# Kernel tuning notes

Hardware: AMD Instinct MI355X
Metric: run time of the kernel (lower is better)

The kernel has to match this reference:

```python
"""One inference step (DEPTH layers) of a hybrid chunk-causal streaming encoder.

Layer (Hymba-style parallel head groups inside a Conformer macaron block):
  x = x + 1/2 * SwiGLU_1(RMSNorm(x))
  h = RMSNorm(x); z = h @ w_in            (single combined input projection)
      z -> [conv value | conv gate | q | k | v]
      conv group : GLU -> causal depthwise conv (31) -> LayerNorm(channels) -> swish
      attn group : GQA 8q/2kv heads, QK RMS-norm, partial rotary (first 16 of 64 dims),
                   chunk-window mask (own chunk + 2 previous chunks), learned per-head sinks
  x = x + concat(conv_out, attn_out) @ w_out   (single output projection)
  x = x + 1/2 * SwiGLU_2(RMSNorm(x))

Inputs:
  x_prompt    (BATCH, SEQ, D_MODEL)          first frames of new streams, positions 0..SEQ-1
  x_sample    (DEC_BATCH, DEC_SEQ, D_MODEL)  next frames, positions PAST_LEN..PAST_LEN+DEC_SEQ-1
  state_conv  (DEPTH, DEC_BATCH, CONV_WIDTH-1, CONV_CH)     last 30 GLU rows per stream
  cache_k_win (DEPTH, DEC_BATCH, WINDOW, N_KV_HEADS, HEAD_DIM) last 128 keys (normed, rotated)
  cache_v_win (DEPTH, DEC_BATCH, WINDOW, N_KV_HEADS, HEAD_DIM) last 128 values
  weights with a leading DEPTH axis.
Outputs (tuple):
  y_prompt          (BATCH, SEQ, D_MODEL)
  y_sample          (DEC_BATCH, DEC_SEQ, D_MODEL)
  conv_state_prompt (DEPTH, BATCH, CONV_WIDTH-1, CONV_CH)
  k_win_prompt      (DEPTH, BATCH, WINDOW, N_KV_HEADS, HEAD_DIM)
  v_win_prompt      (DEPTH, BATCH, WINDOW, N_KV_HEADS, HEAD_DIM)
  conv_state_sample (DEPTH, DEC_BATCH, CONV_WIDTH-1, CONV_CH)
  k_win_sample      (DEPTH, DEC_BATCH, WINDOW, N_KV_HEADS, HEAD_DIM)
  v_win_sample      (DEPTH, DEC_BATCH, WINDOW, N_KV_HEADS, HEAD_DIM)
"""
import jax, jax.numpy as jnp
from jax import lax

D_MODEL = 1024
BATCH = 4
SEQ = 8192
DEPTH = 1
DEC_BATCH = 32
DEC_SEQ = 16
PAST_LEN = 4096

CHUNK = 64
CONV_CH = 512
CONV_WIDTH = 31
N_HEADS = 8
N_KV_HEADS = 2
HEAD_DIM = 64
Q_PER_KV = N_HEADS // N_KV_HEADS
ATTN_WIDTH = N_HEADS * HEAD_DIM
KV_WIDTH = N_KV_HEADS * HEAD_DIM
MIX_WIDTH = CONV_CH + ATTN_WIDTH
IN_COLS = 2 * CONV_CH + ATTN_WIDTH + 2 * KV_WIDTH
SPLITS = [CONV_CH, 2 * CONV_CH, 2 * CONV_CH + ATTN_WIDTH, 2 * CONV_CH + ATTN_WIDTH + KV_WIDTH]
WINDOW = 128
WINDOW_CHUNKS = WINDOW // CHUNK
ROPE_DIM = HEAD_DIM // 4
ROPE_THETA = 500000.0
D_FF = 2816
EPS = 1e-6


def rms_norm(x, g):
    xf = x.astype(jnp.float32)
    y = xf * lax.rsqrt(jnp.mean(xf * xf, axis=-1, keepdims=True) + EPS)
    return (y * g.astype(jnp.float32)).astype(x.dtype)


def layer_norm(x, g, b):
    xf = x.astype(jnp.float32)
    mu = jnp.mean(xf, axis=-1, keepdims=True)
    xc = xf - mu
    y = xc * lax.rsqrt(jnp.mean(xc * xc, axis=-1, keepdims=True) + EPS)
    return (y * g.astype(jnp.float32) + b.astype(jnp.float32)).astype(x.dtype)


def swiglu_ffn(x, g, w_up, w_down):
    a, b = jnp.split(rms_norm(x, g) @ w_up, 2, axis=-1)
    return (jax.nn.silu(a) * b) @ w_down


def partial_rope(x, pos):
    half = ROPE_DIM // 2
    inv = jnp.power(jnp.float32(ROPE_THETA), -jnp.arange(half, dtype=jnp.float32) / half)
    ang = pos.astype(jnp.float32)[:, None] * inv[None, :]
    cos = jnp.cos(ang)[:, None, :]
    sin = jnp.sin(ang)[:, None, :]
    xf = x.astype(jnp.float32)
    x1, x2 = xf[..., :half], xf[..., half:ROPE_DIM]
    out = jnp.concatenate([x1 * cos - x2 * sin, x2 * cos + x1 * sin, xf[..., ROPE_DIM:]], axis=-1)
    return out.astype(x.dtype)


def sink_attend(q, k, v, key_valid, sinks):
    s = jnp.einsum('bnqhgd,bnkhd->bnhgqk', q, k, preferred_element_type=jnp.float32) * (HEAD_DIM ** -0.5)
    if key_valid is not None:
        s = jnp.where(key_valid[None, :, None, None, None, :], s, -jnp.inf)
    sink = jnp.broadcast_to(sinks.astype(jnp.float32).reshape(1, 1, N_KV_HEADS, Q_PER_KV, 1, 1), s.shape[:-1] + (1,))
    p = jax.nn.softmax(jnp.concatenate([s, sink], axis=-1), axis=-1)[..., :-1]
    return jnp.einsum('bnhgqk,bnkhd->bnqhgd', p.astype(v.dtype), v)


def banded_window_attention(q, k, v, sinks):
    B, T = q.shape[:2]
    n_c = T // CHUNK
    qb = q.reshape(B, n_c, CHUNK, N_KV_HEADS, Q_PER_KV, HEAD_DIM)

    def band(t):
        tc = t.reshape(B, n_c, CHUNK, N_KV_HEADS, HEAD_DIM)
        tp = jnp.pad(tc, ((0, 0), (WINDOW_CHUNKS, 0), (0, 0), (0, 0), (0, 0)))
        return jnp.concatenate([tp[:, j:j + n_c] for j in range(WINDOW_CHUNKS + 1)], axis=2)

    kb, vb = band(k), band(v)
    key_chunk = jnp.arange(n_c)[:, None] - WINDOW_CHUNKS + jnp.arange(WINDOW_CHUNKS + 1)[None, :]
    valid = jnp.repeat(key_chunk >= 0, CHUNK, axis=1)
    o = sink_attend(qb, kb, vb, valid, sinks)
    return o.reshape(B, T, ATTN_WIDTH)


def conv_tail(u_hist, w_dw, b_dw, g_cn, b_cn):
    y = lax.conv_general_dilated(u_hist, w_dw[:, None, :], window_strides=(1,), padding='VALID',
                                 dimension_numbers=('NWC', 'WIO', 'NWC'), feature_group_count=CONV_CH)
    return jax.nn.silu(layer_norm(y + b_dw, g_cn, b_cn))


def encoder_layer(x, pos, conv_prev, k_prev, v_prev, g_ff1, w_ff1_in, w_ff1_out, g_mix, w_in, g_q, g_k,
                  sinks, w_dw, b_dw, g_cn, b_cn, w_out, g_ff2, w_ff2_in, w_ff2_out):
    B, T, _ = x.shape
    x = x + 0.5 * swiglu_ffn(x, g_ff1, w_ff1_in, w_ff1_out)
    z = rms_norm(x, g_mix) @ w_in
    cv, cg, q, k, v = jnp.split(z, SPLITS, axis=-1)
    u = cv * jax.nn.sigmoid(cg)
    if conv_prev is None:
        conv_prev = jnp.zeros((B, CONV_WIDTH - 1, CONV_CH), u.dtype)
    u_hist = jnp.concatenate([conv_prev, u], axis=1)
    c_out = conv_tail(u_hist, w_dw, b_dw, g_cn, b_cn)
    new_conv = u_hist[:, -(CONV_WIDTH - 1):]
    q = partial_rope(rms_norm(q.reshape(B, T, N_HEADS, HEAD_DIM), g_q), pos)
    k = partial_rope(rms_norm(k.reshape(B, T, N_KV_HEADS, HEAD_DIM), g_k), pos)
    v = v.reshape(B, T, N_KV_HEADS, HEAD_DIM)
    if k_prev is None:
        a_out = banded_window_attention(q, k, v, sinks)
        k_all, v_all = k, v
    else:
        k_all = jnp.concatenate([k_prev, k], axis=1)
        v_all = jnp.concatenate([v_prev, v], axis=1)
        qs = q.reshape(B, 1, T, N_KV_HEADS, Q_PER_KV, HEAD_DIM)
        a_out = sink_attend(qs, k_all[:, None], v_all[:, None], None, sinks).reshape(B, T, ATTN_WIDTH)
    x = x + jnp.concatenate([c_out, a_out], axis=-1) @ w_out
    x = x + 0.5 * swiglu_ffn(x, g_ff2, w_ff2_in, w_ff2_out)
    return x, new_conv, k_all[:, -WINDOW:], v_all[:, -WINDOW:]


def setup_inputs(seed: int = 0) -> dict:
    key = jax.random.key(seed)
    ks = jax.random.split(key, 24)
    f32 = jnp.float32
    nrm = lambda k, shape, s: jax.random.normal(k, shape, f32) * s
    L = DEPTH
    return {
        "x_prompt": nrm(ks[0], (BATCH, SEQ, D_MODEL), 1.0),
        "x_sample": nrm(ks[1], (DEC_BATCH, DEC_SEQ, D_MODEL), 1.0),
        "state_conv": nrm(ks[2], (L, DEC_BATCH, CONV_WIDTH - 1, CONV_CH), 0.5),
        "cache_k_win": nrm(ks[3], (L, DEC_BATCH, WINDOW, N_KV_HEADS, HEAD_DIM), 1.0),
        "cache_v_win": nrm(ks[4], (L, DEC_BATCH, WINDOW, N_KV_HEADS, HEAD_DIM), 1.0),
        "g_ff1": 1.0 + nrm(ks[5], (L, D_MODEL), 0.02),
        "w_ff1_in": nrm(ks[6], (L, D_MODEL, 2 * D_FF), D_MODEL ** -0.5),
        "w_ff1_out": nrm(ks[7], (L, D_FF, D_MODEL), D_FF ** -0.5),
        "g_mix": 1.0 + nrm(ks[8], (L, D_MODEL), 0.02),
        "w_in": nrm(ks[9], (L, D_MODEL, IN_COLS), D_MODEL ** -0.5),
        "g_q": 1.0 + nrm(ks[10], (L, HEAD_DIM), 0.02),
        "g_k": 1.0 + nrm(ks[11], (L, HEAD_DIM), 0.02),
        "sinks": nrm(ks[12], (L, N_HEADS), 0.5),
        "w_dw": nrm(ks[13], (L, CONV_WIDTH, CONV_CH), CONV_WIDTH ** -0.5),
        "b_dw": nrm(ks[14], (L, CONV_CH), 0.02),
        "g_cn": 1.0 + nrm(ks[15], (L, CONV_CH), 0.02),
        "b_cn": nrm(ks[16], (L, CONV_CH), 0.02),
        "w_out": nrm(ks[17], (L, MIX_WIDTH, D_MODEL), MIX_WIDTH ** -0.5),
        "g_ff2": 1.0 + nrm(ks[18], (L, D_MODEL), 0.02),
        "w_ff2_in": nrm(ks[19], (L, D_MODEL, 2 * D_FF), D_MODEL ** -0.5),
        "w_ff2_out": nrm(ks[20], (L, D_FF, D_MODEL), D_FF ** -0.5),
    }


def reference(x_prompt, x_sample, state_conv, cache_k_win, cache_v_win, g_ff1, w_ff1_in, w_ff1_out,
              g_mix, w_in, g_q, g_k, sinks, w_dw, b_dw, g_cn, b_cn, w_out, g_ff2, w_ff2_in, w_ff2_out):
    pos_p = jnp.arange(x_prompt.shape[1], dtype=jnp.int32)
    pos_s = PAST_LEN + jnp.arange(x_sample.shape[1], dtype=jnp.int32)
    hp, hs = x_prompt, x_sample
    cp_l, kp_l, vp_l, cs_l, kss_l, vs_l = [], [], [], [], [], []
    for l in range(DEPTH):
        w = (g_ff1[l], w_ff1_in[l], w_ff1_out[l], g_mix[l], w_in[l], g_q[l], g_k[l], sinks[l], w_dw[l],
             b_dw[l], g_cn[l], b_cn[l], w_out[l], g_ff2[l], w_ff2_in[l], w_ff2_out[l])
        hp, cp, kp, vp = encoder_layer(hp, pos_p, None, None, None, *w)
        hs, cs, kss, vs = encoder_layer(hs, pos_s, state_conv[l], cache_k_win[l], cache_v_win[l], *w)
        cp_l.append(cp); kp_l.append(kp); vp_l.append(vp)
        cs_l.append(cs); kss_l.append(kss); vs_l.append(vs)
    conv_state_prompt = jnp.stack(cp_l)
    k_win_prompt = jnp.stack(kp_l)
    v_win_prompt = jnp.stack(vp_l)
    conv_state_sample = jnp.stack(cs_l)
    k_win_sample = jnp.stack(kss_l)
    v_win_sample = jnp.stack(vs_l)
    return (hp, hs, conv_state_prompt, k_win_prompt, v_win_prompt, conv_state_sample, k_win_sample, v_win_sample)
```

## Files before the change

kernel.hip:

```cpp
#include <hip/hip_runtime.h>
#include <cstdio>
#include <cstdint>
#include <cmath>

#define LAS __attribute__((address_space(3)))
typedef unsigned short bf16_t;
typedef short bf16x8 __attribute__((ext_vector_type(8)));
typedef float f32x4 __attribute__((ext_vector_type(4)));
typedef float f32x2 __attribute__((ext_vector_type(2)));
typedef unsigned u32x4 __attribute__((ext_vector_type(4)));
typedef unsigned u32x2 __attribute__((ext_vector_type(2)));
typedef int i32x4 __attribute__((ext_vector_type(4)));

constexpr int D = 1024, TP = 8192, NBP = 4, NBS = 32, TS = 16, MP = NBP * TP, MS = NBS * TS, M = MP + MS;
constexpr int FF = 2816, NUP = 2 * FF, NIN = 1792, CC = 512, HD = 64, PAST = 4096;
constexpr int CW = 31, HIST = CW - 1, WIN = 128;
constexpr int KSROWS = 160;
constexpr int USROWS = HIST + TS;
constexpr float EPS = 1e-6f;
constexpr float LOG2E = 1.4426950408889634f;
constexpr float QSCALE = 0.125f * LOG2E;

constexpr size_t O_YP = 0, O_YS = (size_t)MP * D, O_CSP = O_YS + (size_t)MS * D, O_KWP = O_CSP + (size_t)NBP * HIST * CC,
                 O_VWP = O_KWP + (size_t)NBP * WIN * 128, O_CSS = O_VWP + (size_t)NBP * WIN * 128, O_KWS = O_CSS + (size_t)NBS * HIST * CC,
// ... 509 lines not shown
}

struct TItem { const float* W; const float* g; bf16_t* WT; int Nsrc, srccol0, K, destrow0, k0; };
__device__ __forceinline__ void p0_tload(const TItem& t, float (&v)[32], int lane) {
#pragma unroll
    for (int i = 0; i < 32; ++i) { const int kk = 2 * i + (lane >> 5); v[i] = t.W[(size_t)(t.k0 + kk) * t.Nsrc + t.srccol0 + (lane & 31)]; }
}
__device__ __forceinline__ void p0_tfinish(const TItem& t, const float (&v)[32], LAS float* scr, int lane) {
#pragma unroll
    for (int i = 0; i < 32; ++i) { const int kk = 2 * i + (lane >> 5); scr[kk * 33 + (lane & 31)] = v[i]; }
    asm volatile("s_waitcnt lgkmcnt(0)" ::: "memory");
    const int c = lane & 7;
    f32x4 g0 = (f32x4){1.f, 1.f, 1.f, 1.f}, g1 = g0;
    if (t.g) { g0 = *(const f32x4*)(t.g + t.k0 + 8 * c); g1 = *(const f32x4*)(t.g + t.k0 + 8 * c + 4); }
#pragma unroll
    for (int j = 0; j < 4; ++j) { const int n = (lane >> 3) + 8 * j; const LAS float* sp = scr + (8 * c) * 33 + n;
        u32x4 o; o.x = cvt_pk_bf16(sp[0 * 33] * g0.x, sp[1 * 33] * g0.y); o.y = cvt_pk_bf16(sp[2 * 33] * g0.z, sp[3 * 33] * g0.w); o.z = cvt_pk_bf16(sp[4 * 33] * g1.x, sp[5 * 33] * g1.y); o.w = cvt_pk_bf16(sp[6 * 33] * g1.z, sp[7 * 33] * g1.w);
        *(u32x4*)(t.WT + (size_t)(t.destrow0 + n) * t.K + t.k0 + 8 * c) = o; }
    asm volatile("s_waitcnt lgkmcnt(0)" ::: "memory");
}
__device__ __forceinline__ int src_up(int nb) { const int pn = nb >> 3, p0 = (nb & 7) * 32, bj = p0 >> 7; return bj * FF + pn * 128 + (p0 & 127); }
__device__ __forceinline__ int src_in(int nb) {
    const int pn = nb >> 3, p0 = (nb & 7) * 32, bj = p0 >> 7, wc = (p0 & 127) >> 5;
    if (pn < 4) return bj * CC + pn * 128 + wc * 32;
    if (pn < 6) return 1024 + ((pn - 4) * 4 + wc) * 64 + bj * 32;
    return (wc < 2) ? 1536 + wc * 64 + bj * 32 : 1664 + (wc - 2) * 64 + bj * 32;
}

struct Args { const float* in[21]; float* out; unsigned char* ws; float inv[8]; };

constexpr int I_UP = (D / 64) * (NUP / 32), I_DN = (FF / 64) * (D / 32), I_IN = (D / 64) * (NIN / 32), I_O = (D / 64) * (D / 32);
constexpr int NITEMS = 2 * I_UP + 2 * I_DN + I_IN + I_O;
constexpr int NITEMS_EARLY = I_UP + I_DN + I_IN + I_O;
__device__ __forceinline__ TItem p0_decode(const Args& a, int it) {
    unsigned char* ws = a.ws; int r = it < NITEMS ? it : NITEMS - 1; TItem t;
    if (r < I_UP) { const int nblk = NUP / 32, kb = r / nblk, nb = r % nblk; t = TItem{a.in[6], a.in[5], (bf16_t*)(ws + WS_W1T), NUP, src_up(nb), D, nb * 32, kb * 64}; return t; } r -= I_UP;
    if (r < I_DN) { const int nblk = D / 32, kb = r / nblk, nb = r % nblk; t = TItem{a.in[7], nullptr, (bf16_t*)(ws + WS_W2T), D, nb * 32, FF, nb * 32, kb * 64}; return t; } r -= I_DN;
    if (r < I_IN) { const int nblk = NIN / 32, kb = r / nblk, nb = r % nblk; t = TItem{a.in[9], a.in[8], (bf16_t*)(ws + WS_WINT), NIN, src_in(nb), D, nb * 32, kb * 64}; return t; } r -= I_IN;
    if (r < I_O) { const int nblk = D / 32, kb = r / nblk, nb = r % nblk; t = TItem{a.in[17], nullptr, (bf16_t*)(ws + WS_WOT), D, nb * 32, D, nb * 32, kb * 64}; return t; } r -= I_O;
    if (r < I_UP) { const int nblk = NUP / 32, kb = r / nblk, nb = r % nblk; t = TItem{a.in[19], a.in[18], (bf16_t*)(ws + WS_W3T), NUP, src_up(nb), D, nb * 32, kb * 64}; return t; } r -= I_UP;
    { const int nblk = D / 32, kb = r / nblk, nb = r % nblk; t = TItem{a.in[20], nullptr, (bf16_t*)(ws + WS_W4T), D, nb * 32, FF, nb * 32, kb * 64}; return t; }
}
__device__ __forceinline__ void weights_convert(const Args& a, LAS unsigned char* lds, int it0, int it1, int gw, int NGW, int wave, int lane) {
    LAS float* scr = (LAS float*)(lds + wave * 16896);
    for (int it = it0 + gw; it < it1; it += 2 * NGW) {
        const TItem t0 = p0_decode(a, it), t1 = p0_decode(a, it + NGW < it1 ? it + NGW : it);
        float v0[32], v1[32];
        p0_tload(t0, v0, lane); p0_tload(t1, v1, lane);
        p0_tfinish(t0, v0, scr, lane);
        if (it + NGW < it1) p0_tfinish(t1, v1, scr + 64 * 33, lane);
    }
}


__device__ __forceinline__ void w8_strip(const float* W, const float* g, signed char* Wq, float* cs, int nb, LAS unsigned char* lds, int wave, int lane) {
    LAS float* scr = (LAS float*)(lds + wave * 16896);
    LAS float* red = (LAS float*)(lds + 139264);
    const int src0 = src_up(nb), k0 = 128 * wave, c = lane & 7;
    TItem t0{W, nullptr, nullptr, NUP, src0, D, 0, k0}, t1{W, nullptr, nullptr, NUP, src0, D, 0, k0 + 64};
    float v0[32], v1[32];
    p0_tload(t0, v0, lane); p0_tload(t1, v1, lane);
#pragma unroll
    for (int i = 0; i < 32; ++i) { const int kk = 2 * i + (lane >> 5); scr[kk * 33 + (lane & 31)] = v0[i]; scr[64 * 33 + kk * 33 + (lane & 31)] = v1[i]; }
    asm volatile("s_waitcnt lgkmcnt(0)" ::: "memory");
    float val[2][4][8]; float mx[4];
#pragma unroll
    for (int h = 0; h < 2; ++h) { const f32x4 ga = *(const f32x4*)(g + k0 + 64 * h + 8 * c), gb = *(const f32x4*)(g + k0 + 64 * h + 8 * c + 4);
#pragma unroll
        for (int j = 0; j < 4; ++j) { const LAS float* sp = scr + h * (64 * 33) + (8 * c) * 33 + (lane >> 3) + 8 * j;
#pragma unroll
            for (int i = 0; i < 8; ++i) val[h][j][i] = sp[i * 33] * (i < 4 ? ga[i] : gb[i - 4]); } }
#pragma unroll
    for (int j = 0; j < 4; ++j) { float m = 0.f;
#pragma unroll
        for (int h = 0; h < 2; ++h)
#pragma unroll
            for (int i = 0; i < 8; ++i) m = fmaxf(m, fabsf(val[h][j][i]));
        m = fmaxf(m, __shfl_xor(m, 1)); m = fmaxf(m, __shfl_xor(m, 2)); m = fmaxf(m, __shfl_xor(m, 4));
        mx[j] = m; }
    if (c == 0) {
#pragma unroll
        for (int j = 0; j < 4; ++j) red[wave * 32 + (lane >> 3) + 8 * j] = mx[j]; }
    __syncthreads();
#pragma unroll
    for (int j = 0; j < 4; ++j) { float m = 0.f;
#pragma unroll
        for (int w = 0; w < 8; ++w) m = fmaxf(m, red[w * 32 + (lane >> 3) + 8 * j]);
        mx[j] = m; }
#pragma unroll
    for (int j = 0; j < 4; ++j) { const int n = (lane >> 3) + 8 * j; const float inv = mx[j] > 0.f ? 127.0f / mx[j] : 0.f;
        if (wave == 0 && c == 0) cs[nb * 32 + n] = mx[j] > 0.f ? mx[j] * (1.0f / 127.0f) : 1.0f;
#pragma unroll
        for (int h = 0; h < 2; ++h) { unsigned lo = 0u, hi = 0u;
#pragma unroll
            for (int i = 0; i < 4; ++i) { lo |= ((unsigned)(int)rintf(val[h][j][i] * inv) & 0xffu) << (8 * i); hi |= ((unsigned)(int)rintf(val[h][j][4 + i] * inv) & 0xffu) << (8 * i); }
            *(u32x2*)(Wq + (size_t)(nb * 32 + n) * D + k0 + 64 * h + 8 * c) = (u32x2){lo, hi}; } }
    __syncthreads();
}
template <int NR> __device__ __forceinline__ void q8_rows(unsigned char* ws, const float* ssq, int m0, int lane) {
    const bf16_t* AB = (const bf16_t*)(ws + WS_AB); signed char* A8 = (signed char*)(ws + WS_A8); float* RS = (float*)(ws + WS_RS);
    u32x4 xa[NR], xb[NR]; float sq[NR];
#pragma unroll
    for (int q = 0; q < NR; ++q) { const bf16_t* row = AB + (size_t)(m0 + q) * D; xa[q] = *(const u32x4*)(row + 8 * lane); xb[q] = *(const u32x4*)(row + 512 + 8 * lane); sq[q] = lane < 16 ? ssq[(size_t)(m0 + q) * 16 + lane] : 0.f; }
#pragma unroll
    for (int q = 0; q < NR; ++q) {
        float s = dpp_row_sum(sq[q]); s = __builtin_bit_cast(float, __builtin_amdgcn_readfirstlane(__builtin_bit_cast(int, s)));
        const float rstd = rsqrtf(s * (1.0f / D) + EPS);
        float v[16];
#pragma unroll
        for (int i = 0; i < 4; ++i) { const unsigned a = xa[q][i], b = xb[q][i];
            v[2 * i] = __uint_as_float(a << 16) * rstd; v[2 * i + 1] = __uint_as_float(a & 0xffff0000u) * rstd; v[8 + 2 * i] = __uint_as_float(b << 16) * rstd; v[8 + 2 * i + 1] = __uint_as_float(b & 0xffff0000u) * rstd; }
        float m = 0.f;
#pragma unroll
        for (int i = 0; i < 16; ++i) m = fmaxf(m, fabsf(v[i]));
        m = fmaxf(m, __shfl_xor(m, 1)); m = fmaxf(m, __shfl_xor(m, 2)); m = fmaxf(m, __shfl_xor(m, 4)); m = fmaxf(m, __shfl_xor(m, 8)); m = max_rows4(m);
        const float inv = m > 0.f ? 127.0f / m : 0.f;
        unsigned p[4];
#pragma unroll
        for (int i = 0; i < 4; ++i) { unsigned w = 0u;
#pragma unroll
            for (int e = 0; e < 4; ++e) w |= ((unsigned)(int)rintf(v[4 * i + e] * inv) & 0xffu) << (8 * e);
            p[i] = w; }
        signed char* orow = A8 + (size_t)(m0 + q) * D;
        *(u32x2*)(orow + 8 * lane) = (u32x2){p[0], p[1]}; *(u32x2*)(orow + 512 + 8 * lane) = (u32x2){p[2], p[3]};
        if (lane == 0) RS[m0 + q] = m > 0.f ? m * (1.0f / 127.0f) : 1.0f;
    }
}
template <int NR> __device__ __forceinline__ void x_rows(const Args& a, int m0, int lane) {
    bf16_t* AB = (bf16_t*)(a.ws + WS_AB); float* ssq0 = (float*)(a.ws + WS_SSQ0);
    f32x4 v[NR][4];
#pragma unroll
    for (int q = 0; q < NR; ++q) { const int m = m0 + q;
        const float* xrow = (m < MP) ? a.in[0] + (size_t)m * D : a.in[1] + (size_t)(m - MP) * D;
        const f32x4* xr = (const f32x4*)xrow + lane;
#pragma unroll
        for (int j = 0; j < 4; ++j) v[q][j] = xr[64 * j]; }
    float t[NR + 1];
#pragma unroll
    for (int q = 0; q < NR; ++q) { float s = 0.f;
#pragma unroll
        for (int j = 0; j < 4; ++j) s += (v[q][j].x * v[q][j].x + v[q][j].y * v[q][j].y) + (v[q][j].z * v[q][j].z + v[q][j].w * v[q][j].w);
        t[q] = s; }
    t[NR] = 0.f;
#pragma unroll
    for (int q = 0; q < NR; q += 2) wave_sum2(t[q], t[q + 1]);
#pragma unroll
    for (int q = 0; q < NR; ++q) { const int m = m0 + q;
        u32x2* o8 = (u32x2*)(AB + (size_t)m * D) + lane;
#pragma unroll
        for (int j = 0; j < 4; ++j) { u32x2 w; w.x = cvt_pk_bf16(v[q][j].x, v[q][j].y); w.y = cvt_pk_bf16(v[q][j].z, v[q][j].w); o8[64 * j] = w; }
        if (lane < 16) ssq0[(size_t)m * 16 + lane] = (lane == 0) ? t[q] : 0.f; }
}

__device__ __forceinline__ void p0_prologue(const Args& a, LAS unsigned char* lds) {
    int tid = threadIdx.x; asm volatile("" : "+v"(tid));
    const int lane = tid & 63, wave = tid >> 6;
    const int gw = blockIdx.x * 8 + wave, NGW = gridDim.x * 8;
    unsigned char* ws = a.ws;
    weights_convert(a, lds, 0, NITEMS_EARLY, gw, NGW, wave, lane);
    for (int m0 = gw * 8; m0 < MP; m0 += NGW * 8) x_rows<8>(a, m0, lane);
    for (int m = MP + gw; m < M; m += NGW) x_rows<1>(a, m, lane);
    const int gt = blockIdx.x * 512 + tid, NGT = gridDim.x * 512;
    f32x2* rope = (f32x2*)(ws + WS_ROPE);
    for (int i = gt; i < TP * 8; i += NGT) {
        const int pos = i >> 3, k = i & 7;
        const float ang = (float)pos * a.inv[k];
        const double rev = (double)ang * 0.15915494309189535;
        const float fr = (float)(rev - rint(rev));
        rope[i] = (f32x2){__builtin_amdgcn_cosf(fr), __builtin_amdgcn_sinf(fr)};
    }
    bf16_t* KS = (bf16_t*)(ws + WS_KS); bf16_t* VTS = (bf16_t*)(ws + WS_VTS); bf16_t* US = (bf16_t*)(ws + WS_US);
    for (int i = gt; i < NBS * WIN * 128; i += NGT) {
        const int c = i & 127, row = (i >> 7) & (WIN - 1), b = i >> 14;
        const float kv = a.in[3][i], vv = a.in[4][i];
        KS[((size_t)(b * KSROWS + row)) * 128 + c] = f2bf(kv);
        VTS[((size_t)(b * 128 + c)) * KSROWS + row] = f2bf(vv);
        if (row >= TS) { a.out[O_KWS + ((size_t)(b * WIN + row - TS)) * 128 + c] = kv; a.out[O_VWS + ((size_t)(b * WIN + row - TS)) * 128 + c] = vv; }
    }
    for (int i = gt; i < NBS * 128 * 16; i += NGT) { const int k = i & 15, rowd = i >> 4; VTS[(size_t)rowd * KSROWS + WIN + TS + k] = 0; }
    for (int i = gt; i < NBS * HIST * CC; i += NGT) {
        const int c = i & (CC - 1), row = (i >> 9) % HIST, b = (i >> 9) / HIST;
        const float uv = a.in[2][i];
        US[((size_t)(b * USROWS + row)) * CC + c] = f2bf(uv);
        if (row >= TS) a.out[O_CSS + ((size_t)(b * HIST + row - TS)) * CC + c] = uv;
    }
}

constexpr int ATT_VT_OFF = 192 * 128, ATT_VT_STRIDE = 400, ATT_BUF = ATT_VT_OFF + 64 * ATT_VT_STRIDE;
constexpr int ATT_UNITS_P = NBP * (TP / 64) * 2, ATT_UNITS = ATT_UNITS_P + NBS * 2;
constexpr int CONV_UNITS = MP / 16 + NBS;

struct AttUnit { const bf16_t* kb; const bf16_t* vt; int nkt; bool sample; };
__device__ __forceinline__ AttUnit att_decode(unsigned char* ws, int unit) {
    AttUnit u;
    if (unit < ATT_UNITS_P) { const int kh = unit & 1, c = (unit >> 1) & 127, b = unit >> 8, cs = c >= 2 ? c - 2 : 0;
        u.nkt = (c - cs + 1) * 4; u.sample = false;
        u.kb = (const bf16_t*)(ws + WS_KP) + ((size_t)(b * TP + cs * 64)) * 128 + kh * 64;
        u.vt = (const bf16_t*)(ws + WS_VTP) + ((size_t)((b * 2 + kh) * (TP / 64) + cs)) * 4096; }
    else { const int p = unit - ATT_UNITS_P, b = p >> 1, kh = p & 1;
        u.nkt = 9; u.sample = true;
        u.kb = (const bf16_t*)(ws + WS_KS) + ((size_t)(b * KSROWS)) * 128 + kh * 64;
        u.vt = (const bf16_t*)(ws + WS_VTS) + ((size_t)((b * 2 + kh) * 64)) * KSROWS; }
    return u;
}
__device__ __forceinline__ void att_stage_load(const AttUnit& u, int tid, u32x4 (&kp)[3], u32x4 (&vp)[3]) {
    const int nk = u.nkt * 16;
#pragma unroll
    for (int i = 0; i < 3; ++i) {
        const int p = tid + 512 * i; int row = p >> 3; const int ch = p & 7; row = row < nk ? row : nk - 1;
        kp[i] = *(const u32x4*)(u.kb + (size_t)row * 128 + ch * 8);
        if (u.sample) { int pp = p < 1280 ? p : 1279; const int d = pp / 20, q = pp - d * 20; vp[i] = *(const u32x4*)(u.vt + (size_t)d * KSROWS + q * 8); }
        else { const int jmax = (u.nkt >> 2) - 1, j = i < jmax ? i : jmax; vp[i] = *(const u32x4*)(u.vt + (size_t)j * 4096 + (p & 511) * 8); }
    }
}
__device__ __forceinline__ void att_stage_write(const AttUnit& u, int tid, LAS unsigned char* buf, const u32x4 (&kp)[3], const u32x4 (&vp)[3]) {
    const int nk = u.nkt * 16;
#pragma unroll
    for (int i = 0; i < 3; ++i) {
        const int p = tid + 512 * i; int row = p >> 3; const int ch = p & 7; row = row < nk ? row : nk - 1;
        *(LAS u32x4*)(buf + row * 128 + ((ch ^ ((row >> 1) & 7)) << 4)) = kp[i];
        if (u.sample) { int pp = p < 1280 ? p : 1279; const int d = pp / 20, q = pp - d * 20; *(LAS u32x4*)(buf + ATT_VT_OFF + d * ATT_VT_STRIDE + q * 16) = vp[i]; }
        else { const int jmax = (u.nkt >> 2) - 1, j = i < jmax ? i : jmax; const int d = (p & 511) >> 3, q = p & 7; *(LAS u32x4*)(buf + ATT_VT_OFF + d * ATT_VT_STRIDE + j * 128 + q * 16) = vp[i]; }
    }
}
__device__ __forceinline__ void attn_compute(const bf16x8 (&qf)[2][2], LAS const unsigned char* buf, int nkt, float sink0, float sink1, bf16_t* o0, bf16_t* o1, int lane) {
    const int fr = lane & 15, g = lane >> 4;
    f32x4 S[2][12];
    const float NEG = -INFINITY;
#pragma unroll
    for (int kt = 0; kt < 12; ++kt) {
        const int ktc = kt < nkt ? kt : nkt - 1, row = ktc * 16 + fr, sw = (row >> 1) & 7;
        const bf16x8 k0 = *(LAS const bf16x8*)(buf + row * 128 + ((g ^ sw) << 4)), k1 = *(LAS const bf16x8*)(buf + row * 128 + (((g + 4) ^ sw) << 4));
        const bool ok = kt < nkt;
#pragma unroll
        for (int qt = 0; qt < 2; ++qt) {
            f32x4 c = (f32x4){0.f, 0.f, 0.f, 0.f};
            c = __builtin_amdgcn_mfma_f32_16x16x32_bf16(k0, qf[qt][0], c, 0, 0, 0);
            c = __builtin_amdgcn_mfma_f32_16x16x32_bf16(k1, qf[qt][1], c, 0, 0, 0);
            S[qt][kt] = ok ? c : (f32x4){NEG, NEG, NEG, NEG};
        }
    }
    bf16x8 pf[2][6]; float linv[2];
#pragma unroll
    for (int qt = 0; qt < 2; ++qt) {
        const float sink = qt ? sink1 : sink0;
        float mx = sink;
#pragma unroll
        for (int kt = 0; kt < 12; ++kt) mx = fmaxf(mx, fmaxf(fmaxf(S[qt][kt][0], S[qt][kt][1]), fmaxf(S[qt][kt][2], S[qt][kt][3])));
        mx = max_rows4(mx);
        float l = 0.f;
#pragma unroll
        for (int kt = 0; kt < 12; ++kt) {
#pragma unroll
            for (int j = 0; j < 4; ++j) { const float p = __builtin_amdgcn_exp2f(S[qt][kt][j] - mx); S[qt][kt][j] = p; l += p; }
        }
        l = sum_rows4(l);
        l += __builtin_amdgcn_exp2f(sink - mx);
        linv[qt] = 1.0f / l;
#pragma unroll
        for (int kk = 0; kk < 6; ++kk) {
            u32x4 w; w.x = cvt_pk_bf16(S[qt][2 * kk][0], S[qt][2 * kk][1]); w.y = cvt_pk_bf16(S[qt][2 * kk][2], S[qt][2 * kk][3]);
            w.z = cvt_pk_bf16(S[qt][2 * kk + 1][0], S[qt][2 * kk + 1][1]); w.w = cvt_pk_bf16(S[qt][2 * kk + 1][2], S[qt][2 * kk + 1][3]);
            pf[qt][kk] = __builtin_bit_cast(bf16x8, w);
        }
    }
    f32x4 O[2][4];
    const int kkmax = (nkt - 1) >> 1;
    LAS const unsigned char* vb = buf + ATT_VT_OFF + fr * ATT_VT_STRIDE + g * 8;
#pragma unroll
    for (int dt = 0; dt < 4; ++dt) {
        O[0][dt] = (f32x4){0.f, 0.f, 0.f, 0.f}; O[1][dt] = (f32x4){0.f, 0.f, 0.f, 0.f};
#pragma unroll
        for (int kk = 0; kk < 6; ++kk) {
            const int kkc = kk < kkmax ? kk : kkmax;
            const u32x2 a0 = *(LAS const u32x2*)(vb + dt * 16 * ATT_VT_STRIDE + kkc * 64), a1 = *(LAS const u32x2*)(vb + dt * 16 * ATT_VT_STRIDE + kkc * 64 + 32);
            u32x4 aw; aw.x = a0.x; aw.y = a0.y; aw.z = a1.x; aw.w = a1.y;
            const bf16x8 af = __builtin_bit_cast(bf16x8, aw);
            O[0][dt] = __builtin_amdgcn_mfma_f32_16x16x32_bf16(af, pf[0][kk], O[0][dt], 0, 0, 0);
            O[1][dt] = __builtin_amdgcn_mfma_f32_16x16x32_bf16(af, pf[1][kk], O[1][dt], 0, 0, 0);
        }
    }
#pragma unroll
    for (int qt = 0; qt < 2; ++qt) {
        bf16_t* ob = (qt ? o1 : o0) + (size_t)fr * D + 4 * g;
#pragma unroll
        for (int dt = 0; dt < 4; ++dt) {
            const f32x4 v = O[qt][dt] * linv[qt];
            u32x2 w; w.x = cvt_pk_bf16(v[0], v[1]); w.y = cvt_pk_bf16(v[2], v[3]);
            *(u32x2*)(ob + dt * 16) = w;
        }
    }
}

__device__ __forceinline__ void attn_phase(const Args& a, LAS unsigned char* lds, int tid, int first, int G) {
    asm volatile("" : "+v"(tid));
    unsigned char* ws = a.ws;
    const int lane = tid & 63, wave = __builtin_amdgcn_readfirstlane(tid >> 6), fr = lane & 15, g = lane >> 4;
    const bf16_t* Q = (const bf16_t*)(ws + WS_Q); bf16_t* MIX = (bf16_t*)(ws + WS_MIX);
    const float* sinks = a.in[12];
    if (first >= ATT_UNITS) return;
    AttUnit cur = att_decode(ws, first);
    u32x4 kp[3], vp[3];
    att_stage_load(cur, tid, kp, vp);
    int par = 0;
    for (int unit = first; unit < ATT_UNITS; unit += G, par ^= 1) {
        LAS unsigned char* buf = lds + par * ATT_BUF;
        att_stage_write(cur, tid, buf, kp, vp);
        const bf16_t* q0; const bf16_t* q1; bf16_t* o0; bf16_t* o1; float sk0, sk1; bool work;
        if (!cur.sample) { const int kh = unit & 1, c = (unit >> 1) & 127, b = unit >> 8, h = kh * 4 + (wave >> 1), tok0 = c * 64 + (wave & 1) * 32;
            q0 = Q + ((size_t)(b * TP + tok0)) * 512 + h * 64; q1 = q0 + 16 * 512;
            o0 = MIX + ((size_t)(b * TP + tok0)) * D + 512 + h * 64; o1 = o0 + 16 * D; sk0 = sk1 = sinks[h] * LOG2E; work = true; }
        else { const int p = unit - ATT_UNITS_P, b = p >> 1, kh = p & 1, h0 = kh * 4 + (wave & 1) * 2;
            q0 = Q + ((size_t)(MP + b * TS)) * 512 + h0 * 64; q1 = q0 + 64;
            o0 = MIX + ((size_t)(MP + b * TS)) * D + 512 + h0 * 64; o1 = o0 + 64; sk0 = sinks[h0] * LOG2E; sk1 = sinks[h0 + 1] * LOG2E; work = wave < 2; }
// ... 19 lines not shown
}
__device__ __forceinline__ void conv_phase(const Args& a, LAS unsigned char* lds, int tid, int first, int G) {
    asm volatile("" : "+v"(tid));
    unsigned char* ws = a.ws;
    const int ch = tid, wave = tid >> 6, lane = tid & 63;
    if (first >= CONV_UNITS) return;
    const float* wdw = a.in[13] + ch;
    float w[CW];
#pragma unroll
    for (int j = 0; j < CW; ++j) w[j] = wdw[j * CC];
    const float bias = a.in[14][ch];
    const f32x4 gc0 = *(const f32x4*)(a.in[15] + 4 * lane), gc1 = *(const f32x4*)(a.in[15] + 256 + 4 * lane);
    const f32x4 bc0 = *(const f32x4*)(a.in[16] + 4 * lane), bc1 = *(const f32x4*)(a.in[16] + 256 + 4 * lane);
    ConvUnit cur = conv_decode(ws, first, ch);
    bf16_t xr[HIST + 16];
#pragma unroll
    for (int j = 0; j < HIST + 16; ++j) { const int jc = j > cur.jmin ? j : cur.jmin; xr[j] = cur.ub[(size_t)jc * CC]; }
    int par = 0;
    for (int cu = first; cu < CONV_UNITS; cu += G, par ^= 1) {
        const int jmin = cur.jmin; const size_t orow = cur.orow;
        float acc[16];
#pragma unroll
        for (int i = 0; i < 16; ++i) acc[i] = bias;
#pragma unroll
        for (int j = 0; j < HIST + 16; ++j) {
            const float xv = (j >= jmin) ? bf2f(xr[j]) : 0.f;
#pragma unroll
            for (int i = 0; i < 16; ++i) { if (j - i >= 0 && j - i < CW) acc[i] += xv * w[j - i]; }
        }
        __builtin_amdgcn_sched_barrier(0);
        { const int nu = cu + G < CONV_UNITS ? cu + G : cu;
          cur = conv_decode(ws, nu, ch);
#pragma unroll
          for (int j = 0; j < HIST + 16; ++j) { const int jc = j > cur.jmin ? j : cur.jmin; xr[j] = cur.ub[(size_t)jc * CC]; } }
        __builtin_amdgcn_sched_barrier(0);
        LAS float* yb = (LAS float*)lds + par * (16 * CC);
#pragma unroll
        for (int i = 0; i < 16; ++i) yb[i * CC + ch] = acc[i];
        __syncthreads();
        bf16_t* MIX = (bf16_t*)(ws + WS_MIX) + orow * D;
        {
            const int tok = 2 * wave;
            f32x4 v0 = *(const LAS f32x4*)(yb + tok * CC + 4 * lane), v1 = *(const LAS f32x4*)(yb + tok * CC + 256 + 4 * lane);
            f32x4 z0 = *(const LAS f32x4*)(yb + (tok + 1) * CC + 4 * lane), z1 = *(const LAS f32x4*)(yb + (tok + 1) * CC + 256 + 4 * lane);
            float sa = (v0[0] + v0[1]) + (v0[2] + v0[3]) + (v1[0] + v1[1]) + (v1[2] + v1[3]);
            float sb = (z0[0] + z0[1]) + (z0[2] + z0[3]) + (z1[0] + z1[1]) + (z1[2] + z1[3]);
            wave_sum2(sa, sb);
            const float ma = sa * (1.0f / CC), mb = sb * (1.0f / CC);
            v0 = v0 - ma; v1 = v1 - ma; z0 = z0 - mb; z1 = z1 - mb;
            float qa = (v0[0] * v0[0] + v0[1] * v0[1]) + (v0[2] * v0[2] + v0[3] * v0[3]) + (v1[0] * v1[0] + v1[1] * v1[1]) + (v1[2] * v1[2] + v1[3] * v1[3]);
            float qb = (z0[0] * z0[0] + z0[1] * z0[1]) + (z0[2] * z0[2] + z0[3] * z0[3]) + (z1[0] * z1[0] + z1[1] * z1[1]) + (z1[2] * z1[2] + z1[3] * z1[3]);
            wave_sum2(qa, qb);
            const float ra = rsqrtf(qa * (1.0f / CC) + EPS), rb = rsqrtf(qb * (1.0f / CC) + EPS);
            v0 = v0 * ra * gc0 + bc0; v1 = v1 * ra * gc1 + bc1; z0 = z0 * rb * gc0 + bc0; z1 = z1 * rb * gc1 + bc1;
            u32x2 o0, o1, p0, p1;
            o0.x = cvt_pk_bf16(silu_f(v0[0]), silu_f(v0[1])); o0.y = cvt_pk_bf16(silu_f(v0[2]), silu_f(v0[3]));
            o1.x = cvt_pk_bf16(silu_f(v1[0]), silu_f(v1[1])); o1.y = cvt_pk_bf16(silu_f(v1[2]), silu_f(v1[3]));
            p0.x = cvt_pk_bf16(silu_f(z0[0]), silu_f(z0[1])); p0.y = cvt_pk_bf16(silu_f(z0[2]), silu_f(z0[3]));
            p1.x = cvt_pk_bf16(silu_f(z1[0]), silu_f(z1[1])); p1.y = cvt_pk_bf16(silu_f(z1[2]), silu_f(z1[3]));
            *(u32x2*)(MIX + (size_t)tok * D + 4 * lane) = o0; *(u32x2*)(MIX + (size_t)tok * D + 256 + 4 * lane) = o1;
            *(u32x2*)(MIX + (size_t)(tok + 1) * D + 4 * lane) = p0; *(u32x2*)(MIX + (size_t)(tok + 1) * D + 256 + 4 * lane) = p1;
        }
    }
    __syncthreads();
}

#define XB_TMO      128
#define XB_XCNT(j)  (256  + 64 * (j))
#define XB_XSUB(j)  (1280 + 64 * (j))
#define XB_XGEN(j)  (2304 + 64 * (j))
#define XB_TOP      3328
#define XB_TOPGEN   3392
#define XCD_BAR_WORDS 3456
#define XB_SPIN_CAP (1u << 18)
__device__ __forceinline__ unsigned xb_ld(unsigned* p)              { return __hip_atomic_load(p, __ATOMIC_RELAXED, __HIP_MEMORY_SCOPE_AGENT); }
__device__ __forceinline__ unsigned xb_add(unsigned* p, unsigned v) { return __hip_atomic_fetch_add(p, v, __ATOMIC_RELAXED, __HIP_MEMORY_SCOPE_AGENT); }
__device__ __forceinline__ unsigned xb_xcc_id() { return (unsigned)__builtin_amdgcn_s_getreg((3 << 11) | 20) & 0xFu; }
#define XB_SPIN(cond, bar) do { unsigned _sp = 0; while (cond) { __builtin_amdgcn_s_sleep(1); \
    if ((++_sp & 255u) == 0u) { if (xb_ld(&(bar)[XB_TMO])) break; if (_sp > XB_SPIN_CAP) { atomicAdd(&(bar)[XB_TMO], 1u); break; } } } } while (0)
struct XcdBarrier { unsigned* bar; unsigned x; volatile LAS unsigned* st; };
__device__ __forceinline__ XcdBarrier xcd_barrier_post(unsigned* bar, volatile LAS unsigned* st) {
    XcdBarrier b; b.bar = bar; b.x = xb_xcc_id(); b.st = st;
    if (threadIdx.x == 0) (void)xb_add(&bar[XB_XCNT(b.x)], 1u);
    return b;
}
__device__ __forceinline__ void xcd_barrier_complete(unsigned* bar, unsigned x, unsigned& nloc, unsigned& nx) {
    const unsigned G = gridDim.x * gridDim.y * gridDim.z;
    unsigned sum, cnt, mine, sp = 0u;
    for (;;) {
        sum = 0u; cnt = 0u; mine = 0u;
#pragma unroll
        for (unsigned j = 0; j < 16; ++j) { const unsigned c = xb_ld(&bar[XB_XCNT(j)]); sum += c; cnt += (c > 0u) ? 1u : 0u; mine = (j == x) ? c : mine; }
        if (sum == G) break;
        __builtin_amdgcn_s_sleep(1);
        if ((++sp & 255u) == 0u) { if (xb_ld(&bar[XB_TMO])) break; if (sp > XB_SPIN_CAP) { atomicAdd(&bar[XB_TMO], 1u); break; } }
    }
    nloc = mine > 0u ? mine : 1u; nx = cnt > 0u ? cnt : 1u;
}
__device__ __forceinline__ void xcd_barrier(const XcdBarrier& b) {
    asm volatile("s_waitcnt vmcnt(0)" ::: "memory");
    __syncthreads();
    if (threadIdx.x == 0) {
        unsigned* bar = b.bar;
        __builtin_amdgcn_s_waitcnt(0);
        unsigned nloc = b.st[0], nx = b.st[1];
        if (nloc == 0u) { xcd_barrier_complete(bar, b.x, nloc, nx); b.st[0] = nloc; b.st[1] = nx; }
        const unsigned old = xb_add(&bar[XB_XSUB(b.x)], 1u);
        const unsigned gen = old / nloc;
        if (old + 1u == (gen + 1u) * nloc) {
            __builtin_amdgcn_fence(__ATOMIC_RELEASE, "agent");
            asm volatile("s_waitcnt vmcnt(0)" ::: "memory");
            const unsigned og = xb_add(&bar[XB_TOP], 1u);
            const unsigned tg = og / nx;
            if (og + 1u == (tg + 1u) * nx) xb_add(&bar[XB_TOPGEN], 1u);
            else XB_SPIN(xb_ld(&bar[XB_TOPGEN]) == tg, bar);
            __builtin_amdgcn_fence(__ATOMIC_ACQUIRE, "agent");
            xb_add(&bar[XB_XGEN(b.x)], 1u);
            asm volatile("s_waitcnt vmcnt(0)" ::: "memory");
        } else {
            XB_SPIN(xb_ld(&bar[XB_XGEN(b.x)]) == gen, bar);
            __builtin_amdgcn_fence(__ATOMIC_ACQUIRE, "agent");
            asm volatile("s_waitcnt vmcnt(0)" ::: "memory");
        }
    }
    __syncthreads();
}
constexpr int MISC_OFF = 151552;
constexpr size_t CTL_ZERO_BYTES = 65536;
constexpr int CW_BAR = 4096;

__global__ void __launch_bounds__(512, 2) hymba_fwd(Args a) {
    extern __shared__ __attribute__((aligned(16))) unsigned char lds_raw[];
    LAS unsigned char* lds = (LAS unsigned char*)lds_raw;
    unsigned char* ws = a.ws;
    const int tid = threadIdx.x, lane = tid & 63, wave = __builtin_amdgcn_readfirstlane(tid >> 6);
    const int G = gridDim.x, bid = blockIdx.x;
    for (int u = tid; u < (LDS_BYTES - MISC_OFF) / 4; u += 512) ((LAS unsigned*)(lds + MISC_OFF))[u] = 0u;
    __syncthreads();
    const XcdBarrier bar = xcd_barrier_post((unsigned*)ws + CW_BAR, (volatile LAS unsigned*)(lds + MISC_OFF) + 8);
#define GRID_BAR() xcd_barrier(bar)

    bf16_t* AB = (bf16_t*)(ws + WS_AB); bf16_t* ACT = (bf16_t*)(ws + WS_ACT);
    float* ssq0 = (float*)(ws + WS_SSQ0); float* ssq1 = (float*)(ws + WS_SSQ1); float* ssq2 = (float*)(ws + WS_SSQ2);

#ifndef PROBE_DUP
#define PROBE_DUP -1
#endif
#ifndef PHASE_MASK
#define PHASE_MASK 0xff
#endif
#define REPS(k) if (PHASE_MASK & (1 << (k))) for (int rep_ = 0; rep_ < ((PROBE_DUP == (k)) ? 2 : 1); ++rep_)
    REPS(0) { p0_prologue(a, lds); GRID_BAR(); }
    REPS(1) {
    { pg8::Gemm g{AB, (const bf16_t*)(ws + WS_W1T), MP, NUP, D}; pg8::StaticOrder S; S.init(MP, NUP, G, bid);
      EpiSwiglu E{ACT, ssq0, lds};
      for (int pass = 0; pass < 2; ++pass) { if (((pass ^ (bid >> 6)) & 1) == 0) { pg8::gemm_phase<EpiSwiglu, pg8::StaticOrder, true, true>(lds, g, S, E); } else { small_gemm<1, 4, false>(AB, (const bf16_t*)(ws + WS_W1T), NUP, D, E, lds, bid, G, wave, lane); } } }
    GRID_BAR(); }
    REPS(2) {
    { pg8::Gemm g{ACT, (const bf16_t*)(ws + WS_W2T), MP, D, FF}; pg8::StaticOrder S; S.init(MP, D, G, bid);
      EpiResid<0> E{a.in[0], a.in[1], nullptr, AB, ssq1, 0.5f};
      for (int pass = 0; pass < 2; ++pass) { if (((pass ^ (bid >> 6)) & 1) == 0) { pg8::gemm_phase<EpiResid<0>, pg8::StaticOrder, true, true>(lds, g, S, E); } else { small_gemm<8, 2, false>(ACT, (const bf16_t*)(ws + WS_W2T), D, FF, E, lds, bid, G, wave, lane); } } }
    GRID_BAR(); }
    REPS(3) {
    { pg8::Gemm g{AB, (const bf16_t*)(ws + WS_WINT), MP, NIN, D}; pg8::StaticOrder S; S.init(MP, NIN, G, bid);
      EpiInProj E{ws, a.in[10], a.in[11], a.out, lds};
      pg8::gemm_phase<EpiInProj, pg8::StaticOrder, true, true>(lds, g, S, E);
      small_gemm<1, 4, false>(AB, (const bf16_t*)(ws + WS_WINT), NIN, D, E, lds, G - 1 - bid, G, wave, lane, 2);
      if (rep_ == 0 && bid >= G / 2) { int ln = lane; asm volatile("" : "+v"(ln));
        weights_convert(a, lds, NITEMS_EARLY + I_UP, NITEMS, (bid - G / 2) * 8 + wave, (G - G / 2) * 8, wave, ln);
        __syncthreads();
        for (int nb = bid - G / 2; nb < NUP / 32; nb += G - G / 2) w8_strip(a.in[19], a.in[18], (signed char*)(ws + WS_W3Q), (float*)(ws + WS_CS3), nb, lds, wave, ln); } }
    GRID_BAR(); }
    REPS(4) {
#ifndef PROBE_P4SUB
#define PROBE_P4SUB 0
#endif
    if (!(rep_ == 1 && PROBE_P4SUB == 2)) attn_phase(a, lds, tid, bid, G);
    if (!(rep_ == 1 && PROBE_P4SUB == 1)) conv_phase(a, lds, tid, G - 1 - bid, G);
    GRID_BAR(); }
    REPS(5) {
    { pg8::Gemm g{(const bf16_t*)(ws + WS_MIX), (const bf16_t*)(ws + WS_WOT), MP, D, D}; pg8::StaticOrder S; S.init(MP, D, G, bid);
      EpiResid<1> E{nullptr, nullptr, nullptr, AB, ssq2, 1.0f};
      for (int pass = 0; pass < 2; ++pass) { if (((pass ^ (bid >> 6)) & 1) == 0) { pg8::gemm_phase<EpiResid<1>, pg8::StaticOrder, true, true>(lds, g, S, E); } else { small_gemm<8, 2, false>((const bf16_t*)(ws + WS_MIX), (const bf16_t*)(ws + WS_WOT), D, D, E, lds, bid, G, wave, lane); } } }
    GRID_BAR(); }
    { const int gw = bid * 8 + wave, NGW = G * 8; int ln = lane; asm volatile("" : "+v"(ln));
      for (int m0 = gw * 4; m0 < M; m0 += NGW * 4) q8_rows<4>(ws, ssq2, m0, ln);
      GRID_BAR(); }
    REPS(6) {
    { pg8::Gemm g{(const bf16_t*)(ws + WS_A8), (const bf16_t*)(ws + WS_W3Q), MP, NUP, D / 2}; pg8::StaticOrder S; S.init(MP, NUP, G, bid);
      EpiSwigluI8 E{ACT, (const float*)(ws + WS_RS), (const float*)(ws + WS_CS3), lds};
      for (int pass = 0; pass < 2; ++pass) { if (((pass ^ (bid >> 6)) & 1) == 0) { pg8::gemm_phase<EpiSwigluI8, pg8::StaticOrder, true, true, true>(lds, g, S, E); } else { small_gemm<1, 4, true>((const bf16_t*)(ws + WS_A8), (const bf16_t*)(ws + WS_W3Q), NUP, D / 2, E, lds, bid, G, wave, lane); } } }
    GRID_BAR(); }
    REPS(7) { pg8::Gemm g{ACT, (const bf16_t*)(ws + WS_W4T), MP, D, FF}; pg8::StaticOrder S; S.init(MP, D, G, bid);
      EpiResid<2> E{nullptr, nullptr, a.out, AB, nullptr, 0.5f};
      for (int pass = 0; pass < 2; ++pass) { if (((pass ^ (bid >> 6)) & 1) == 0) { pg8::gemm_phase<EpiResid<2>, pg8::StaticOrder, true, true>(lds, g, S, E); } else { small_gemm<8, 2, false>(ACT, (const bf16_t*)(ws + WS_W4T), D, FF, E, lds, bid, G, wave, lane); } } }
}

extern "C" void kernel_launch(void* const* d_in, const int* in_sizes, int n_in, void* d_out, int out_size, void* d_ws, size_t ws_size, hipStream_t stream) {
    static int grid = 0;
    if (grid == 0) {
        if (n_in != 21 || (size_t)out_size != O_END || ws_size < WS_END) { fprintf(stderr, "kernel_launch: unexpected shapes: n_in %d out %d ws %zu (need %zu)\n", n_in, out_size, ws_size, (size_t)WS_END); grid = -1; return; }
        int dev = 0, cus = 0, per_cu = 0;
        (void)hipGetDevice(&dev);
        (void)hipDeviceGetAttribute(&cus, hipDeviceAttributeMultiprocessorCount, dev);
        if (cus != 256) fprintf(stderr, "kernel_launch: note: built for a 256-CU device (one workgroup per CU), this device reports %d\n", cus);
        if (hipFuncSetAttribute((const void*)hymba_fwd, hipFuncAttributeMaxDynamicSharedMemorySize, LDS_BYTES) != hipSuccess) { fprintf(stderr, "kernel_launch: hipFuncSetAttribute failed\n"); grid = -1; return; }
        if (hipOccupancyMaxActiveBlocksPerMultiprocessor(&per_cu, (const void*)hymba_fwd, 512, LDS_BYTES) != hipSuccess || per_cu < 1) { fprintf(stderr, "kernel_launch: occupancy query failed (%d)\n", per_cu); grid = -1; (void)hipGetLastError(); return; }
        grid = cus;
    }
    if (grid < 0) return;
    Args a{};
    for (int i = 0; i < 21; ++i) a.in[i] = (const float*)d_in[i];
    a.out = (float*)d_out; a.ws = (unsigned char*)d_ws;
    for (int i = 0; i < 8; ++i) a.inv[i] = powf(500000.0f, -(float)i / 8.0f);
    if (hipMemsetAsync(d_ws, 0, CTL_ZERO_BYTES, stream) != hipSuccess) { fprintf(stderr, "kernel_launch: memset failed\n"); return; }
    hipLaunchKernelGGL(hymba_fwd, dim3(grid), dim3(512), LDS_BYTES, stream, a);
    const hipError_t e = hipPeekAtLastError();
    if (e != hipSuccess) fprintf(stderr, "kernel_launch: launch failed: %s (grid %d)\n", hipGetErrorString(e), grid);
}
```

Measured before the change: 1.304 ms.

## Quantize first FFN up-projection to int8 with per-row and per-column scales

The prologue now quantizes the input rows to int8 with a per-row absmax scale folded together with the RMSNorm rstd, and quantizes the FF1 up-projection weights to int8 strips with column scales. Phase 1 then runs the SwiGLU GEMM on int8 MFMA paths with a dequantizing epilogue instead of bf16. The aim is to roughly double matrix throughput and halve operand bandwidth on this GEMM. The cost is reduced numerical accuracy. The prologue also changes: FF1 weights are converted by w8_strip and the remaining weight conversion starts from I_UP.

```diff
diff --git a/kernel.hip b/kernel.hip
--- a/kernel.hip
+++ b/kernel.hip
@@ -685,14 +685,46 @@
         if (lane < 16) ssq0[(size_t)m * 16 + lane] = (lane == 0) ? t[q] : 0.f; }
 }
 
+template <int NR> __device__ __forceinline__ void xq8_rows(const Args& a, int m0, int lane) {
+    signed char* A8 = (signed char*)(a.ws + WS_A8); float* RS = (float*)(a.ws + WS_RS);
+    f32x4 v[NR][4];
+#pragma unroll
+    for (int q = 0; q < NR; ++q) { const int m = m0 + q;
+        const float* xrow = (m < MP) ? a.in[0] + (size_t)m * D : a.in[1] + (size_t)(m - MP) * D;
+        const f32x4* xr = (const f32x4*)xrow + lane;
+#pragma unroll
+        for (int j = 0; j < 4; ++j) v[q][j] = xr[64 * j]; }
+    float t[NR + 1], mxv[NR + 1];
+#pragma unroll
+    for (int q = 0; q < NR; ++q) { float s = 0.f, m = 0.f;
+#pragma unroll
+        for (int j = 0; j < 4; ++j) { s += (v[q][j].x * v[q][j].x + v[q][j].y * v[q][j].y) + (v[q][j].z * v[q][j].z + v[q][j].w * v[q][j].w);
+            m = fmaxf(fmaxf(m, fmaxf(fabsf(v[q][j].x), fabsf(v[q][j].y))), fmaxf(fabsf(v[q][j].z), fabsf(v[q][j].w))); }
+        t[q] = s; mxv[q] = m; }
+    t[NR] = 0.f;
+#pragma unroll
+    for (int q = 0; q < NR; q += 2) wave_sum2(t[q], t[q + 1]);
+#pragma unroll
+    for (int q = 0; q < NR; ++q) { const int m = m0 + q;
+        float mx = mxv[q]; mx = fmaxf(mx, __shfl_xor(mx, 1)); mx = fmaxf(mx, __shfl_xor(mx, 2)); mx = fmaxf(mx, __shfl_xor(mx, 4)); mx = fmaxf(mx, __shfl_xor(mx, 8)); mx = max_rows4(mx);
+        const float rstd = rsqrtf(t[q] * (1.0f / D) + EPS), inv = mx > 0.f ? 127.0f / mx : 0.f;
+        unsigned* o4 = (unsigned*)(A8 + (size_t)m * D) + lane;
+#pragma unroll
+        for (int j = 0; j < 4; ++j) { const f32x4 x4 = v[q][j];
+            o4[64 * j] = ((unsigned)(int)rintf(x4.x * inv) & 0xffu) | (((unsigned)(int)rintf(x4.y * inv) & 0xffu) << 8) | (((unsigned)(int)rintf(x4.z * inv) & 0xffu) << 16) | (((unsigned)(int)rintf(x4.w * inv) & 0xffu) << 24); }
+        if (lane == 0) RS[m] = mx > 0.f ? mx * rstd * (1.0f / 127.0f) : 1.0f; }
+}
+
 __device__ __forceinline__ void p0_prologue(const Args& a, LAS unsigned char* lds) {
     int tid = threadIdx.x; asm volatile("" : "+v"(tid));
     const int lane = tid & 63, wave = tid >> 6;
     const int gw = blockIdx.x * 8 + wave, NGW = gridDim.x * 8;
     unsigned char* ws = a.ws;
-    weights_convert(a, lds, 0, NITEMS_EARLY, gw, NGW, wave, lane);
-    for (int m0 = gw * 8; m0 < MP; m0 += NGW * 8) x_rows<8>(a, m0, lane);
-    for (int m = MP + gw; m < M; m += NGW) x_rows<1>(a, m, lane);
+    for (int nb = blockIdx.x; nb < NUP / 32; nb += gridDim.x) w8_strip(a.in[6], a.in[5], (signed char*)(ws + WS_W1Q), (float*)(ws + WS_CS1), nb, lds, wave, lane);
+    { const int nsw = (NUP / 32) * 8, gwr = gw >= nsw ? gw - nsw : gw + NGW - nsw;
+      weights_convert(a, lds, I_UP, NITEMS_EARLY, NGW > nsw ? gwr : gw, NGW, wave, lane); }
+    for (int m0 = gw * 8; m0 < MP; m0 += NGW * 8) xq8_rows<8>(a, m0, lane);
+    for (int m = MP + gw; m < M; m += NGW) xq8_rows<1>(a, m, lane);
     const int gt = blockIdx.x * 512 + tid, NGT = gridDim.x * 512;
     f32x2* rope = (f32x2*)(ws + WS_ROPE);
     for (int i = gt; i < TP * 8; i += NGT) {
@@ -1018,9 +1050,9 @@
 #define REPS(k) if (PHASE_MASK & (1 << (k))) for (int rep_ = 0; rep_ < ((PROBE_DUP == (k)) ? 2 : 1); ++rep_)
     REPS(0) { p0_prologue(a, lds); GRID_BAR(); }
     REPS(1) {
-    { pg8::Gemm g{AB, (const bf16_t*)(ws + WS_W1T), MP, NUP, D}; pg8::StaticOrder S; S.init(MP, NUP, G, bid);
-      EpiSwiglu E{ACT, ssq0, lds};
-      for (int pass = 0; pass < 2; ++pass) { if (((pass ^ (bid >> 6)) & 1) == 0) { pg8::gemm_phase<EpiSwiglu, pg8::StaticOrder, true, true>(lds, g, S, E); } else { small_gemm<1, 4, false>(AB, (const bf16_t*)(ws + WS_W1T), NUP, D, E, lds, bid, G, wave, lane); } } }
+    { pg8::Gemm g{(const bf16_t*)(ws + WS_A8), (const bf16_t*)(ws + WS_W1Q), MP, NUP, D / 2}; pg8::StaticOrder S; S.init(MP, NUP, G, bid);
+      EpiSwigluI8 E{ACT, (const float*)(ws + WS_RS), (const float*)(ws + WS_CS1), lds};
+      for (int pass = 0; pass < 2; ++pass) { if (((pass ^ (bid >> 6)) & 1) == 0) { pg8::gemm_phase<EpiSwigluI8, pg8::StaticOrder, true, true, true>(lds, g, S, E); } else { small_gemm<1, 4, true>((const bf16_t*)(ws + WS_A8), (const bf16_t*)(ws + WS_W1Q), NUP, D / 2, E, lds, bid, G, wave, lane); } } }
     GRID_BAR(); }
     REPS(2) {
     { pg8::Gemm g{ACT, (const bf16_t*)(ws + WS_W2T), MP, D, FF}; pg8::StaticOrder S; S.init(MP, D, G, bid);
```

Result: faster. 1.176 ms (-9.8%).
